# Kernel tuning notes

Hardware: AMD Instinct MI355X
Metric: run time of the kernel (lower is better)

## Reference

```python
import jax, jax.numpy as jnp
from jax import lax

D_MODEL = 2048
BATCH = 1
SEQ = 8192
DEPTH = 4

GRID_W = 64
CTX_LEN = 256
RMS_EPS = 1e-6
N_BRANCH = 3
BRANCH_WIDTH = D_MODEL // 2

A_HEAD_DIM = 64
A_HEADS = BRANCH_WIDTH // A_HEAD_DIM
A_WIDTH = A_HEADS * A_HEAD_DIM
LORA_W = 96
LORA_A = 96
LORA_G = 256
GN_EPS = 64e-5
RWKV_COLS = 3 * A_WIDTH + 2 * LORA_W + 2 * LORA_A + LORA_G

QK_NOPE = 128
QK_ROPE = 64
V_DIM = 128
B_HEADS = BRANCH_WIDTH // V_DIM
Q_LORA = 448
KV_LORA = 128
MLA_COLS = Q_LORA + KV_LORA + QK_ROPE
MLA_SCALE = (QK_NOPE + QK_ROPE) ** -0.5
ROPE_BASE = 10000.0

C_HEAD_DIM = 64
C_HEADS = BRANCH_WIDTH // C_HEAD_DIM
C_WIDTH = C_HEADS * C_HEAD_DIM
WIN_ROWS = 8
WIN_COLS = 16
NA_COLS = 3 * C_WIDTH
NA_SCALE = C_HEAD_DIM ** -0.5

GATE_COLS = N_BRANCH * D_MODEL
IN_COLS = RWKV_COLS + MLA_COLS + NA_COLS + GATE_COLS
D_FF = 4 * D_MODEL
Q_BLOCK = 128


def split_cols(u, sizes):
    out, start = [], 0
    for s in sizes:
        out.append(u[..., start:start + s])
        start += s
    return out


def rms_norm(x, g):
    xf = x.astype(jnp.float32)
    y = xf * lax.rsqrt(jnp.mean(xf * xf, axis=-1, keepdims=True) + RMS_EPS)
    return (y * g.astype(jnp.float32)).astype(x.dtype)


def modulate(h, shift, scale):
    return h * (1.0 + scale) + shift


def sq_relu_mlp(h, w1, w2):
    return jnp.square(jax.nn.relu(h @ w1)) @ w2


def axial_angles(seq):
    t = jnp.arange(seq)
    row = (t // GRID_W).astype(jnp.float32)
    col = (t % GRID_W).astype(jnp.float32)
    n_freq = QK_ROPE // 4
    inv = ROPE_BASE ** (-jnp.arange(n_freq, dtype=jnp.float32) / n_freq)
    return row[:, None] * inv[None, :], col[:, None] * inv[None, :]


def rotate_half(x, ang):
    n = x.shape[-1] // 2
    cos, sin = jnp.cos(ang).astype(x.dtype), jnp.sin(ang).astype(x.dtype)
    x1, x2 = x[..., :n], x[..., n:]
    return jnp.concatenate([x1 * cos - x2 * sin, x1 * sin + x2 * cos], axis=-1)


def rope_2d(x, ang_row, ang_col):
    h = QK_ROPE // 2
    return jnp.concatenate([rotate_half(x[..., :h], ang_row), rotate_half(x[..., h:], ang_col)], axis=-1)


def blocked_attention(q, k, v, scale):
    B, Tq, H, dq = q.shape
    nb = Tq // Q_BLOCK
    qb = jnp.moveaxis(q.reshape(B, nb, Q_BLOCK, H, dq), 1, 0)

    def one_block(qi):
        s = jnp.einsum("bqhd,bkhd->bhqk", qi, k).astype(jnp.float32) * scale
        p = jax.nn.softmax(s, axis=-1).astype(v.dtype)
        return jnp.einsum("bhqk,bkhd->bqhd", p, v)

    o = lax.map(one_block, qb)
    return jnp.moveaxis(o, 0, 1).reshape(B, Tq, H * v.shape[-1])


def dw_conv3(u, w):
    up = jnp.pad(u, ((0, 0), (1, 1), (0, 0)))
    return w[0] * up[:, :-2] + w[1] * up[:, 1:-1] + w[2] * up[:, 2:]


def heads_a(t):
    return t.reshape(*t.shape[:-1], A_HEADS, A_HEAD_DIM)


def rwkv_prepare(u, lp):
    B, T, _ = u.shape
    f32 = jnp.float32
    u = dw_conv3(u, lp["rwkv_conv"])
    r, k, v, wd, ad, gd = split_cols(u, (A_WIDTH, A_WIDTH, A_WIDTH, 2 * LORA_W, 2 * LORA_A, LORA_G))
    wd = wd.reshape(B, T, 2, LORA_W)
    ad = ad.reshape(B, T, 2, LORA_A)
    z = (lp["rwkv_w0"] + jnp.einsum("btzl,zlc->btzc", jnp.tanh(wd), lp["rwkv_w_up"])).astype(f32)
    decay = jnp.exp(-jnp.exp(-jax.nn.softplus(-z) - 0.5))
    a = jax.nn.sigmoid((lp["rwkv_a0"] + jnp.einsum("btzl,zlc->btzc", ad, lp["rwkv_a_up"])).astype(f32))
    kf = k.astype(f32)
    kk = heads_a(kf * lp["rwkv_k_k"].astype(f32))
    kk = kk / jnp.maximum(jnp.sqrt(jnp.sum(kk * kk, axis=-1, keepdims=True)), 1e-12)
    k_dir = kf[:, :, None, :] * (1.0 + (a - 1.0) * lp["rwkv_k_a"].astype(f32))
    return {"r": heads_a(r.astype(f32)), "k": heads_a(k_dir), "v": heads_a(v.astype(f32)),
            "kk": kk, "w": heads_a(decay), "a": heads_a(a), "gd": gd}


def rwkv7_scan(s0, p, d, reverse, with_outputs):
    w, k, a = p["w"][:, :, d], p["k"][:, :, d], p["a"][:, :, d]
    kk, v = p["kk"], p["v"]
    xs = (w, k, v, kk, kk * a) + ((p["r"],) if with_outputs else ())
    xs = tuple(jnp.moveaxis(t, 1, 0) for t in xs)

    def step(S, inp):
        w_t, k_t, v_t, kk_t, b_t = inp[:5]
        sa = jnp.einsum("bhvk,bhk->bhv", S, kk_t)
        S = S * w_t[:, :, None, :] - sa[..., None] * b_t[:, :, None, :] + v_t[..., None] * k_t[:, :, None, :]
        y = jnp.einsum("bhvk,bhk->bhv", S, inp[5]) if with_outputs else None
        return S, y

    s_fin, ys = lax.scan(step, s0, xs, reverse=reverse)
    return s_fin, (jnp.moveaxis(ys, 0, 1) if with_outputs else None)


def rwkv_readout(y, p, lp):
    B, T = y.shape[:2]
    mu = jnp.mean(y, axis=-1, keepdims=True)
    var = jnp.mean(jnp.square(y - mu), axis=-1, keepdims=True)
    yn = ((y - mu) * lax.rsqrt(var + GN_EPS)).reshape(B, T, A_WIDTH) * lp["rwkv_ln_g"] + lp["rwkv_ln_b"]
    k_mean = 0.5 * (p["k"][:, :, 0] + p["k"][:, :, 1])
    bonus = (jnp.sum(p["r"] * k_mean * lp["rwkv_r_k"], axis=-1, keepdims=True) * p["v"]).reshape(B, T, A_WIDTH)
    g = jax.nn.sigmoid(p["gd"]) @ lp["rwkv_g_up"]
    return (yn + bonus) * g


def rwkv_mixer(u, u_c, lp, need_ctx_out):
    p, pc = rwkv_prepare(u, lp), rwkv_prepare(u_c, lp)
    s0 = jnp.zeros((u.shape[0], A_HEADS, A_HEAD_DIM, A_HEAD_DIM), jnp.float32)
    ys, ys_c = [], []
    for d, reverse in enumerate((False, True)):
        s_ctx, y_c = rwkv7_scan(s0, pc, d, reverse, need_ctx_out)
        _, y_l = rwkv7_scan(s_ctx, p, d, reverse, True)
        ys.append(y_l)
        ys_c.append(y_c)
    out = rwkv_readout(ys[0] + ys[1], p, lp).astype(u.dtype)
    out_c = rwkv_readout(ys_c[0] + ys_c[1], pc, lp).astype(u.dtype) if need_ctx_out else None
    return out, out_c


def mla_queries(u, lp, ang_row, ang_col, rotate):
    B, T, _ = u.shape
    q = (rms_norm(u[..., :Q_LORA], lp["mla_q_norm_g"]) @ lp["mla_w_uq"]).reshape(B, T, B_HEADS, QK_NOPE + QK_ROPE)
    if rotate:
        q = jnp.concatenate([q[..., :QK_NOPE], rope_2d(q[..., QK_NOPE:], ang_row[:, None], ang_col[:, None])], axis=-1)
    return q


def mla_keys(u, lp, ang_row, ang_col, rotate):
    B, T, _ = u.shape
    _, kvd, kr = split_cols(u, (Q_LORA, KV_LORA, QK_ROPE))
    kv = (rms_norm(kvd, lp["mla_kv_norm_g"]) @ lp["mla_w_ukv"]).reshape(B, T, B_HEADS, QK_NOPE + V_DIM)
    k_pe = rope_2d(kr, ang_row, ang_col) if rotate else kr
    k = jnp.concatenate([kv[..., :QK_NOPE], jnp.broadcast_to(k_pe[:, :, None, :], (B, T, B_HEADS, QK_ROPE))], axis=-1)
    return k, kv[..., QK_NOPE:]


def mla_mixer(u, u_c, lp, ang_row, ang_col, need_ctx_out):
    k_c, v_c = mla_keys(u_c, lp, None, None, False)
    k_l, v_l = mla_keys(u, lp, ang_row, ang_col, True)
    q_l = mla_queries(u, lp, ang_row, ang_col, True)
    k_all = jnp.concatenate([k_c, k_l], axis=1)
    v_all = jnp.concatenate([v_c, v_l], axis=1)
    out = blocked_attention(q_l, k_all, v_all, MLA_SCALE)
    out_c = blocked_attention(mla_queries(u_c, lp, None, None, False), k_c, v_c, MLA_SCALE) if need_ctx_out else None
    return out, out_c


def na_mixer(u, u_c, rpb, need_ctx_out):
    B, T, _ = u.shape
    L = u_c.shape[1]
    rows = T // GRID_W
    wr = min(WIN_ROWS, rows)
    q, k, v = [t.reshape(B, rows, GRID_W, C_HEADS, C_HEAD_DIM) for t in split_cols(u, (C_WIDTH,) * 3)]
    qc, kc, vc = [t.reshape(B, L, C_HEADS, C_HEAD_DIM) for t in split_cols(u_c, (C_WIDTH,) * 3)]
    cols = jnp.arange(GRID_W)
    col_idx = jnp.clip(cols - WIN_COLS // 2, 0, GRID_W - WIN_COLS)[:, None] + jnp.arange(WIN_COLS)
    rpb_cols = rpb[:, :, col_idx - cols[:, None] + WIN_COLS - 1]
    n_win = wr * WIN_COLS

    def one_row(i):
        r0 = jnp.clip(i - wr // 2, 0, rows - wr)
        q_i = lax.dynamic_index_in_dim(q, i, axis=1, keepdims=False)
        k_win = lax.dynamic_slice_in_dim(k, r0, wr, axis=1)[:, :, col_idx]
        v_win = lax.dynamic_slice_in_dim(v, r0, wr, axis=1)[:, :, col_idx]
        bias = jnp.take(rpb_cols, r0 + jnp.arange(wr) - i + WIN_ROWS - 1, axis=1)
        s_win = (jnp.einsum("bqhd,brqchd->bhqrc", q_i, k_win).astype(jnp.float32) * NA_SCALE
                 + jnp.transpose(bias, (0, 2, 1, 3))[None].astype(jnp.float32))
        s_ctx = jnp.einsum("bqhd,bkhd->bhqk", q_i, kc).astype(jnp.float32) * NA_SCALE
        s = jnp.concatenate([s_win.reshape(B, C_HEADS, GRID_W, n_win), s_ctx], axis=-1)
        p = jax.nn.softmax(s, axis=-1).astype(v.dtype)
        p_win = p[..., :n_win].reshape(B, C_HEADS, GRID_W, wr, WIN_COLS)
        return (jnp.einsum("bhqrc,brqchd->bqhd", p_win, v_win)
                + jnp.einsum("bhqk,bkhd->bqhd", p[..., n_win:], vc))

    o = lax.map(one_row, jnp.arange(rows))
    out = jnp.moveaxis(o, 0, 1).reshape(B, T, C_WIDTH)
    out_c = blocked_attention(qc, kc, vc, NA_SCALE) if need_ctx_out else None
    return out, out_c


def merge_branches(ys, ug, w_branch, w_out):
    gates = jax.nn.sigmoid(ug.astype(jnp.float32)).astype(ug.dtype)
    merged = gates[..., :D_MODEL] * (ys[0] @ w_branch[0])
    for i in range(1, N_BRANCH):
        merged = merged + gates[..., i * D_MODEL:(i + 1) * D_MODEL] * (ys[i] @ w_branch[i])
    return merged @ w_out


def token_mixers(h, hc, lp, ang_row, ang_col, need_ctx_out):
    sizes = (RWKV_COLS, MLA_COLS, NA_COLS, GATE_COLS)
    ua, ub, uc, ug = split_cols(h @ lp["w_in"], sizes)
    ua_c, ub_c, uc_c, ug_c = split_cols(hc @ lp["w_in"], sizes)
    ya, ya_c = rwkv_mixer(ua, ua_c, lp, need_ctx_out)
    yb, yb_c = mla_mixer(ub, ub_c, lp, ang_row, ang_col, need_ctx_out)
    yc, yc_c = na_mixer(uc, uc_c, lp["na_rpb"], need_ctx_out)
    out = merge_branches((ya, yb, yc), ug, lp["w_branch"], lp["w_out"])
# ... rest of the reference not shown
```

## Files before the change

kernel.hip:

```cpp
#include <hip/hip_runtime.h>
#include <cstdio>
#include <cstdint>

#define LAS __attribute__((address_space(3)))
typedef unsigned short bf16_t;
typedef short bf16x8 __attribute__((ext_vector_type(8)));
typedef short bf16x4 __attribute__((ext_vector_type(4)));
typedef float f32x4 __attribute__((ext_vector_type(4)));
typedef float f32x2 __attribute__((ext_vector_type(2)));
typedef unsigned u32x4 __attribute__((ext_vector_type(4)));
typedef unsigned u32x2 __attribute__((ext_vector_type(2)));

constexpr int D = 2048, SEQ = 8192, CTXL = 256, MROWS = SEQ + CTXL, DEPTH = 4, GRIDW = 64;
constexpr int IN_COLS = 13568, RWKV_COLS = 3712, MLA_OFF = 3712, NA_OFF = 4352, GATE_OFF = 7424, DFF = 8192;
constexpr int AW = 1024;
constexpr int QLORA = 448, KVLORA = 128, QKROPE = 64, QKNOPE = 128, VDIM = 128, BHEADS = 8, QHD = 192;
constexpr float RMS_EPS = 1e-6f, GN_EPS = 64e-5f;
constexpr float LOG2E = 1.4426950408889634f;

constexpr size_t al256(size_t x) { return (x + 255) & ~(size_t)255; }
constexpr size_t WS_CTL = 0;
constexpr size_t CTL_BYTES = 65536;
constexpr size_t WS_MOD = WS_CTL + CTL_BYTES;
constexpr size_t WS_LBIAS = al256(WS_MOD + (size_t)DEPTH * 2 * 6 * D * 4);
// ... 520 lines not shown
            const float ang = pos * inv;
            rt[2 * i] = cosf(ang); rt[2 * i + 1] = sinf(ang);
        }
    }
    {
        float* lb = (float*)(ws + WS_LBIAS);
        for (int i = F.bid * NTHREADS + F.tid; i < DEPTH * 5 * AW; i += F.nb * NTHREADS) { const int l = i / (5 * AW), r = i % (5 * AW), grp = r / AW, c = r % AW;
            lb[i] = grp < 2 ? F.in[I_W0][((size_t)l * 2 + grp) * AW + c] : (grp < 4 ? F.in[I_A0][((size_t)l * 2 + grp - 2) * AW + c] : 0.f); }
        f32x4* X = (f32x4*)(ws + WS_X);
        const f32x4* x = (const f32x4*)F.in[I_X]; const f32x4* cx = (const f32x4*)F.in[I_CTX];
        const size_t n1 = (size_t)SEQ * D / 4, n2 = (size_t)CTXL * D / 4;
        for (size_t i = (size_t)F.bid * NTHREADS + F.tid; i < n1 + n2; i += (size_t)F.nb * NTHREADS) X[i] = (i < n1) ? x[i] : cx[i - n1];
        u32x4* z = (u32x4*)(ws + WS_LA); const size_t nz = (WS_KPE - WS_LA) / 16;
        for (size_t i = (size_t)F.bid * NTHREADS + F.tid; i < nz; i += (size_t)F.nb * NTHREADS) z[i] = __builtin_bit_cast(u32x4, zero4v());
    }
}

__device__ __forceinline__ void norm_phase(const Frame& F, int l, int which, const float* parts, int nparts) {
    float* X = (float*)(F.ws + WS_X); bf16_t* H = (bf16_t*)(F.ws + WS_H);
    const float* g = F.in[which ? I_NMLPG : I_NMIXG] + (size_t)l * D;
    const float* mod = (const float*)(F.ws + WS_MOD) + (size_t)l * 2 * 6 * D;
    f32x4 ga[8], sh[8];
#pragma unroll
    for (int i = 0; i < 8; ++i) { const int c = i * 256 + F.lane * 4; const float* m = mod + which * 3 * D;
        ga[i] = *(const f32x4*)(g + c) * (*(const f32x4*)(m + D + c) + 1.0f); sh[i] = *(const f32x4*)(m + c); }
    bool ctxp = false;
    const int row0 = F.bid * 8 + F.wave, rstep = F.nb * 8;
    f32x4 nx[8];
    if (row0 < MROWS) {
#pragma unroll
        for (int i = 0; i < 8; ++i) nx[i] = *(const f32x4*)(X + (size_t)row0 * D + i * 256 + F.lane * 4);
    }
    for (int row = row0; row < MROWS; row += rstep) {
        float* xr = X + (size_t)row * D;
        f32x4 v[8]; float ss = 0.f;
#pragma unroll
        for (int i = 0; i < 8; ++i) v[i] = nx[i];
        if (row + rstep < MROWS) {
#pragma unroll
            for (int i = 0; i < 8; ++i) nx[i] = *(const f32x4*)(xr + (size_t)rstep * D + i * 256 + F.lane * 4);
        }
        if (row >= SEQ) {
            if (!ctxp) { ctxp = true; const float* m = mod + 6 * D + which * 3 * D;
#pragma unroll
                for (int i = 0; i < 8; ++i) { const int c = i * 256 + F.lane * 4; ga[i] = *(const f32x4*)(g + c) * (*(const f32x4*)(m + D + c) + 1.0f); sh[i] = *(const f32x4*)(m + c); } }
            if (nparts > 0) {
                const float* pp = parts + (size_t)(row - SEQ) * D + F.lane * 4;
                for (int s = 0; s < nparts; ++s) {
#pragma unroll
                    for (int i = 0; i < 8; ++i) v[i] += *(const f32x4*)(pp + (size_t)s * CTXL * D + i * 256);
                }
#pragma unroll
                for (int i = 0; i < 8; ++i) *(f32x4*)(xr + i * 256 + F.lane * 4) = v[i];
            }
        }
#pragma unroll
        for (int i = 0; i < 8; ++i) ss += v[i][0] * v[i][0] + v[i][1] * v[i][1] + v[i][2] * v[i][2] + v[i][3] * v[i][3];
        ss = wave_sum(ss, F.lane);
        const float rstd = rsqrtf(ss * (1.0f / D) + RMS_EPS);
#pragma unroll
        for (int i = 0; i < 8; ++i) {
            const f32x4 h = (v[i] * rstd) * ga[i] + sh[i];
            u32x2 w; w.x = cvt_pk_bf16(h[0], h[1]); w.y = cvt_pk_bf16(h[2], h[3]);
            *(u32x2*)(H + (size_t)row * D + i * 256 + F.lane * 4) = w;
        }
    }
}

__device__ __forceinline__ void final_norm_phase(const Frame& F) {
    const float* X = (const float*)(F.ws + WS_X); const float* g = F.in[I_FNG];
    for (int row = F.bid * 8 + F.wave; row < SEQ; row += F.nb * 8) {
        const float* xr = X + (size_t)row * D;
        f32x4 v[8]; float ss = 0.f;
#pragma unroll
        for (int i = 0; i < 8; ++i) { v[i] = *(const f32x4*)(xr + i * 256 + F.lane * 4); ss += v[i][0] * v[i][0] + v[i][1] * v[i][1] + v[i][2] * v[i][2] + v[i][3] * v[i][3]; }
        ss = wave_sum(ss, F.lane);
        const float rstd = rsqrtf(ss * (1.0f / D) + RMS_EPS);
#pragma unroll
        for (int i = 0; i < 8; ++i) { const int c = i * 256 + F.lane * 4; *(f32x4*)(F.out + (size_t)row * D + c) = (v[i] * rstd) * *(const f32x4*)(g + c); }
    }
}

__device__ __forceinline__ void prep1_phase(const Frame& F, int l) {
    unsigned char* ws = F.ws;
    const bf16_t* U = (const bf16_t*)(ws + WS_U);
    float* Rf = (float*)(ws + WS_RF); float* Kf = (float*)(ws + WS_KF); float* Vf = (float*)(ws + WS_VF);
    bf16_t* LA = (bf16_t*)(ws + WS_LA); bf16_t* QL = (bf16_t*)(ws + WS_QL); bf16_t* KVL = (bf16_t*)(ws + WS_KVL); bf16_t* KC = (bf16_t*)(ws + WS_KC);
    const float* conv = F.in[I_CONV] + (size_t)l * 3 * RWKV_COLS;
    const float* qg = F.in[I_QNG] + (size_t)l * QLORA; const float* kvg = F.in[I_KVNG] + (size_t)l * KVLORA;
    const float* rope = (const float*)(ws + WS_ROPE);
    const u32x4 zero4 = __builtin_bit_cast(u32x4, zero4v());
    LAS float* cw = (LAS float*)F.lds;
    __syncthreads();
    for (int i = F.tid; i < 3 * RWKV_COLS / 4; i += NTHREADS) *(LAS f32x4*)(cw + 4 * i) = *(const f32x4*)(conv + 4 * i);
    __syncthreads();
    for (int row = F.bid * 8 + F.wave; row < MROWS; row += F.nb * 8) {
        const bool lat = row < SEQ; const int rr = lat ? row : row - SEQ, slen = lat ? SEQ : CTXL;
        const bool hp = rr > 0, hn = rr < slen - 1;
        const bf16_t* uc = U + (size_t)row * IN_COLS;
        u32x4 wc_[8], wp_[8], wn_[8];
#pragma unroll
        for (int it = 0; it < 8; ++it) {
            const int gi = it * 64 + F.lane, col = (gi < RWKV_COLS / 8 ? gi : 0) * 8;
            wc_[it] = *(const u32x4*)(uc + col);
            wp_[it] = hp ? *(const u32x4*)(uc - IN_COLS + col) : zero4;
            wn_[it] = hn ? *(const u32x4*)(uc + IN_COLS + col) : zero4;
        }
        asm volatile("" ::: "memory");
#pragma unroll
        for (int it = 0; it < 8; ++it) {
            const int gi = it * 64 + F.lane;
            if (gi < RWKV_COLS / 8) {
                const int col = gi * 8;
                float c[8], p[8], n[8], o[8]; unpack8(wc_[it], c); unpack8(wp_[it], p); unpack8(wn_[it], n);
                const f32x4 k0a = *(const LAS f32x4*)(cw + col), k0b = *(const LAS f32x4*)(cw + col + 4);
                const f32x4 k1a = *(const LAS f32x4*)(cw + RWKV_COLS + col), k1b = *(const LAS f32x4*)(cw + RWKV_COLS + col + 4);
                const f32x4 k2a = *(const LAS f32x4*)(cw + 2 * RWKV_COLS + col), k2b = *(const LAS f32x4*)(cw + 2 * RWKV_COLS + col + 4);
#pragma unroll
                for (int j = 0; j < 4; ++j) { o[j] = k0a[j] * p[j] + k1a[j] * c[j] + k2a[j] * n[j]; o[4 + j] = k0b[j] * p[4 + j] + k1b[j] * c[4 + j] + k2b[j] * n[4 + j]; }
                if (it < 6) {
                    float* dst = (it < 2 ? Rf : (it < 4 ? Kf : Vf)) + (size_t)row * AW + (it & 1) * 512 + F.lane * 8;
                    *(f32x4*)dst = (f32x4){o[0], o[1], o[2], o[3]}; *(f32x4*)(dst + 4) = (f32x4){o[4], o[5], o[6], o[7]};
                } else if (col < 3264) {
                    const int d = (col - 3072) >= 96 ? 1 : 0, cc = (col - 3072) - 96 * d;
#pragma unroll
                    for (int j = 0; j < 8; ++j) o[j] = tanhf(o[j]);
                    *(u32x4*)(LA + ((size_t)d * MROWS + row) * 256 + cc) = pack8(o);
                } else if (col < 3456) {
                    const int d = (col - 3264) >= 96 ? 1 : 0, cc = (col - 3264) - 96 * d;
                    *(u32x4*)(LA + ((size_t)(2 + d) * MROWS + row) * 256 + cc) = pack8(o);
                } else {
#pragma unroll
                    for (int j = 0; j < 8; ++j) o[j] = sigmoidf_(o[j]);
                    *(u32x4*)(LA + ((size_t)4 * MROWS + row) * 256 + (col - 3456)) = pack8(o);
                }
            }
        }
        {
            float x[8]; float ss = 0.f;
            if (F.lane < 56) { unpack8(*(const u32x4*)(uc + MLA_OFF + F.lane * 8), x);
#pragma unroll
                for (int j = 0; j < 8; ++j) ss += x[j] * x[j]; }
            ss = wave_sum(ss, F.lane);
            const float rstd = rsqrtf(ss * (1.0f / QLORA) + RMS_EPS);
            if (F.lane < 56) {
#pragma unroll
                for (int j = 0; j < 8; ++j) x[j] = x[j] * rstd * qg[F.lane * 8 + j];
                *(u32x4*)(QL + (size_t)row * 512 + F.lane * 8) = pack8(x);
            }
            float y[8]; float s2 = 0.f;
            if (F.lane < 16) { unpack8(*(const u32x4*)(uc + MLA_OFF + QLORA + F.lane * 8), y);
#pragma unroll
                for (int j = 0; j < 8; ++j) s2 += y[j] * y[j]; }
            s2 = wave_sum(s2, F.lane);
            const float rstd2 = rsqrtf(s2 * (1.0f / KVLORA) + RMS_EPS);
            if (F.lane < 16) {
#pragma unroll
                for (int j = 0; j < 8; ++j) y[j] = y[j] * rstd2 * kvg[F.lane * 8 + j];
                *(u32x4*)(KVL + (size_t)row * 256 + F.lane * 8) = pack8(y);
            }
        }
        {
            const float xv = bf2f(uc[MLA_OFF + QLORA + KVLORA + F.lane]);
            const float pv = shx(xv, 16, F.lane);
            float o = xv;
            if (lat) {
                const int ai = (F.lane < 32 ? 0 : 16) + (F.lane & 15);
                const float cs = rope[((size_t)row * 32 + ai) * 2], sn = rope[((size_t)row * 32 + ai) * 2 + 1];
                o = ((F.lane & 16) == 0) ? (xv * cs - pv * sn) : (pv * sn + xv * cs);
            }
            const bf16_t ob = f2bf(o);
#pragma unroll
            for (int hh = 0; hh < 8; ++hh) KC[(size_t)row * 1536 + hh * 192 + 128 + F.lane] = ob;
        }
    }
}

constexpr int SC_TC = 32;
constexpr int SC_STEP_FLOATS = 6 * 64;
constexpr int SC_BUF_BYTES = SC_TC * SC_STEP_FLOATS * 4;
constexpr int SC_CS_OFF = 2 * SC_BUF_BYTES;
constexpr int SC_Y_OFF = SC_CS_OFF + 2 * SC_TC * 2 * 4;

__device__ __forceinline__ float dpp_allsum16(float x) {
    x += __int_as_float(__builtin_amdgcn_update_dpp(0, __float_as_int(x), 0xB1, 0xF, 0xF, true));
    x += __int_as_float(__builtin_amdgcn_update_dpp(0, __float_as_int(x), 0x4E, 0xF, 0xF, true));
    x += __int_as_float(__builtin_amdgcn_update_dpp(0, __float_as_int(x), 0x141, 0xF, 0xF, true));
    x += __int_as_float(__builtin_amdgcn_update_dpp(0, __float_as_int(x), 0x140, 0xF, 0xF, true));
    return x;
}

__device__ __forceinline__ int scan_row(int dir, int s) {
    if (dir == 0) return s < CTXL ? SEQ + s : s - CTXL;
    return s < CTXL ? SEQ + (CTXL - 1) - s : (SEQ - 1) - (s - CTXL);
}

__device__ __forceinline__ void readout_phase(const Frame& F, int l) {
    unsigned char* ws = F.ws;
    const float* Rf = (const float*)(ws + WS_RF); const float* Kf = (const float*)(ws + WS_KF); const float* Vf = (const float*)(ws + WS_VF);
    const float* A0 = (const float*)(ws + WS_AD); const float* A1 = A0 + (size_t)MROWS * AW;
    const float* Y0 = (const float*)(ws + WS_Y); const float* Y1 = Y0 + (size_t)MROWS * AW;
    const float* G = (const float*)(ws + WS_G);
    bf16_t* YC = (bf16_t*)(ws + WS_YCAT);
    const float* lng = F.in[I_LNG] + (size_t)l * AW; const float* lnb = F.in[I_LNB] + (size_t)l * AW;
    const float* ka = F.in[I_KA] + (size_t)l * AW; const float* rk = F.in[I_RK] + (size_t)l * AW;
    for (int it = F.bid * 8 + F.wave; it < MROWS * 16; it += F.nb * 8) {
        const int row = it >> 4, head = it & 15, c = head * 64 + F.lane;
        const size_t o = (size_t)row * AW + c;
        const float y = Y0[o] + Y1[o];
        const float mu = wave_sum(y, F.lane) * (1.0f / 64.0f);
        const float dv = y - mu;
        const float var = wave_sum(dv * dv, F.lane) * (1.0f / 64.0f);
        const float yn = dv * rsqrtf(var + GN_EPS) * lng[c] + lnb[c];
        const float k = Kf[o], kac = ka[c];
        const float kmean = 0.5f * (k * (1.0f + (sigmoidf_(A0[o]) - 1.0f) * kac) + k * (1.0f + (sigmoidf_(A1[o]) - 1.0f) * kac));
        const float bsum = wave_sum(Rf[o] * kmean * rk[c], F.lane);
        const float outv = (yn + bsum * Vf[o]) * G[o];
        YC[(size_t)row * 3072 + c] = f2bf(outv);
    }
}

constexpr float NEG_BIG = -1.0e30f;
__device__ __forceinline__ float fexp2(float x) { return __builtin_amdgcn_exp2f(x); }
__device__ __forceinline__ bf16x8 tr_pair(const LAS unsigned char* p0, const LAS unsigned char* p1) {
    const bf16x4 a = __builtin_amdgcn_ds_read_tr16_b64_v4i16((LAS bf16x4*)p0), b = __builtin_amdgcn_ds_read_tr16_b64_v4i16((LAS bf16x4*)p1);
    return (bf16x8){a[0], a[1], a[2], a[3], b[0], b[1], b[2], b[3]};
}
template <int NKS> __device__ __forceinline__ void sm_update(f32x4 (&s)[NKS], float& m, float& l, float& alpha, int lane, float sc) {
    float mx = fmaxf(fmaxf(s[0][0], s[0][1]), fmaxf(s[0][2], s[0][3]));
#pragma unroll
    for (int k = 1; k < NKS; ++k) mx = fmaxf(fmaxf(mx, s[k][0]), fmaxf(fmaxf(s[k][1], s[k][2]), s[k][3]));
    mx = rows_max(mx);
    const float mn = fmaxf(m, mx * sc); alpha = fexp2(m - mn); m = mn;
    float sum = 0.f;
#pragma unroll
    for (int k = 0; k < NKS; ++k) {
#pragma unroll
        for (int j = 0; j < 4; ++j) { const float p = fexp2(__builtin_fmaf(s[k][j], sc, -mn)); s[k][j] = p; sum += p; } }
    l = l * alpha + sum;
}
__device__ __forceinline__ bf16x8 pack_p(const f32x4 a, const f32x4 b) {
    u32x4 w; w.x = cvt_pk_bf16(a[0], a[1]); w.y = cvt_pk_bf16(a[2], a[3]); w.z = cvt_pk_bf16(b[0], b[1]); w.w = cvt_pk_bf16(b[2], b[3]);
    return __builtin_bit_cast(bf16x8, w);
}

typedef float f32x16 __attribute__((ext_vector_type(16)));
constexpr int MA_KSTR = 400, MA_VSTR = 288, MA_KBUF = 64 * MA_KSTR, MA_VBUF = 64 * MA_VSTR;
constexpr int MA_K_OFF = 0, MA_V_OFF = 3 * MA_KBUF;
static_assert(MA_V_OFF + 3 * MA_VBUF <= LDS_BAR_OFF - 64, "MLA LDS map");
#define MFMA32(a, b, c) __builtin_amdgcn_mfma_f32_32x32x16_bf16(a, b, c, 0, 0, 0)

__device__ __forceinline__ void mla_unit(const Frame& F, int h, int q0, int key0, int ntiles) {
    unsigned char* ws = F.ws;
    const bf16_t* Q = (const bf16_t*)(ws + WS_Q); const bf16_t* KC = (const bf16_t*)(ws + WS_KC); const bf16_t* VC = (const bf16_t*)(ws + WS_VC);
    const float* rope = (const float*)(ws + WS_ROPE);
    bf16_t* YC = (bf16_t*)(ws + WS_YCAT);
    const int ql = F.lane & 31, hh = F.lane >> 5, qr = q0 + F.wave * 32 + ql;
    constexpr float SC = 0.07216878364870322f * LOG2E;
    bf16x8 Qf[12];
    {
        const bf16_t* qp = Q + (size_t)qr * 1536 + h * QHD;
#pragma unroll
        for (int ks = 0; ks < 8; ++ks) Qf[ks] = *(const bf16x8*)(qp + 16 * ks + 8 * hh);
#pragma unroll
        for (int ks = 8; ks < 12; ++ks) {
            const int d0 = 16 * ks + 8 * hh;
            const u32x4 own = *(const u32x4*)(qp + d0);
            if (qr < SEQ) {
                const u32x4 par = *(const u32x4*)(qp + d0 + ((ks & 1) ? -16 : 16));
                float xo[8], xp[8], o[8]; unpack8(own, xo); unpack8(par, xp);
                const float* rp = rope + ((size_t)qr * 32 + ((ks - 8) >> 1) * 16 + 8 * hh) * 2;
#pragma unroll
                for (int j = 0; j < 8; ++j) { const float cs = rp[2 * j], sn = rp[2 * j + 1]; o[j] = (ks & 1) ? (xp[j] * sn + xo[j] * cs) : (xo[j] * cs - xp[j] * sn); }
                Qf[ks] = __builtin_bit_cast(bf16x8, pack8(o));
            } else Qf[ks] = __builtin_bit_cast(bf16x8, own);
        }
    }
    f32x16 O[4];
#pragma unroll
    for (int dt = 0; dt < 4; ++dt) { const f32x4 z = zero4v();
#pragma unroll
        for (int r = 0; r < 16; ++r) O[dt][r] = z[r & 3]; }
    float m = NEG_BIG, l = 0.f;
    unsigned ko[4], vo[3];
#pragma unroll
    for (int i = 0; i < 4; ++i) { const int sl = ((i < 3) ? (F.wave + 8 * i) : 24) * 64 + F.lane, key = sl / 25, part = sl - key * 25;
        ko[i] = (unsigned)((key0 + key) * 1536 + h * 192 + ((part < 24) ? part : 0) * 8) * 2u; }
#pragma unroll
    for (int i = 0; i < 3; ++i) { const int sl = ((i < 2) ? (F.wave + 8 * i) : (16 + (F.wave & 1))) * 64 + F.lane, key = sl / 18, part = sl - key * 18;
        vo[i] = (unsigned)((key0 + key) * 1024 + h * 128 + ((part < 16) ? part : 0) * 8) * 2u; }
    const __amdgpu_buffer_rsrc_t rK = __builtin_amdgcn_make_buffer_rsrc((void*)KC, 0, 0x7ffffff0, 0x00020000), rV = __builtin_amdgcn_make_buffer_rsrc((void*)VC, 0, 0x7ffffff0, 0x00020000);
#define MLA_DMA(t_, slot_) do { const int ks_ = (t_) * (64 * 1536 * 2), vs_ = (t_) * (64 * 1024 * 2); \
        LAS unsigned char* kb_ = F.lds + MA_K_OFF + (slot_) * MA_KBUF; LAS unsigned char* vb_ = F.lds + MA_V_OFF + (slot_) * MA_VBUF; \
        _Pragma("unroll") for (int i = 0; i < 3; ++i) __builtin_amdgcn_raw_ptr_buffer_load_lds(rK, (LAS void*)(kb_ + (F.wave + 8 * i) * 1024), 16, ko[i], ks_, 0, 0); \
        if (F.wave == 6) __builtin_amdgcn_raw_ptr_buffer_load_lds(rK, (LAS void*)(kb_ + 24 * 1024), 16, ko[3], ks_, 0, 0); \
        _Pragma("unroll") for (int i = 0; i < 2; ++i) __builtin_amdgcn_raw_ptr_buffer_load_lds(rV, (LAS void*)(vb_ + (F.wave + 8 * i) * 1024), 16, vo[i], vs_, 0, 0); \
        if (F.wave == 4 || F.wave == 5) __builtin_amdgcn_raw_ptr_buffer_load_lds(rV, (LAS void*)(vb_ + (16 + (F.wave & 1)) * 1024), 16, vo[2], vs_, 0, 0); } while (0)
    __syncthreads();
    MLA_DMA(0, 0); MLA_DMA(1, 1);
    asm volatile("s_waitcnt vmcnt(0)" ::: "memory");
    lds_barrier();
    const int krd = ql * MA_KSTR + 16 * hh;
    const int vrd = (4 * hh + ((F.lane & 15) >> 2)) * MA_VSTR + (((F.lane >> 4) & 1) * 16 + (F.lane & 3) * 4) * 2;
    int sc = 0, sn2 = 2;
    for (int t = 0; t < ntiles; ++t) {
        if (t + 2 < ntiles) MLA_DMA(t + 2, sn2);
        const LAS unsigned char* kb = F.lds + MA_K_OFF + sc * MA_KBUF;
        const LAS unsigned char* vb = F.lds + MA_V_OFF + sc * MA_VBUF;
        f32x16 s[2];
#pragma unroll
        for (int kt = 0; kt < 2; ++kt) {
            { const f32x4 z = zero4v();
#pragma unroll
              for (int r = 0; r < 16; ++r) s[kt][r] = z[r & 3]; }
#pragma unroll
            for (int ks = 0; ks < 12; ++ks) { const bf16x8 kf = *(const LAS bf16x8*)(kb + krd + kt * 32 * MA_KSTR + ks * 32); s[kt] = MFMA32(kf, Qf[ks], s[kt]); }
        }
        float mx = fmaxf(fmaxf(s[0][0], s[0][1]), s[0][2]);
#pragma unroll
        for (int kt = 0; kt < 2; ++kt)
#pragma unroll
            for (int r = 0; r < 16; ++r) mx = fmaxf(mx, s[kt][r]);
        { const auto q2 = __builtin_amdgcn_permlane32_swap(__float_as_uint(mx), __float_as_uint(mx), false, false); mx = fmaxf(__uint_as_float(q2[0]), __uint_as_float(q2[1])); }
        const float mn = fmaxf(m, mx * SC), alpha = fexp2(m - mn); m = mn;
        float sum = 0.f;
#pragma unroll
        for (int kt = 0; kt < 2; ++kt)
#pragma unroll
            for (int r = 0; r < 16; ++r) { const float p = fexp2(__builtin_fmaf(s[kt][r], SC, -mn)); s[kt][r] = p; sum += p; }
        l = l * alpha + sum;
        if (__builtin_amdgcn_ballot_w64(alpha != 1.0f) != 0ull) {
#pragma unroll
            for (int dt = 0; dt < 4; ++dt) O[dt] = O[dt] * alpha; }
        bf16x8 Pf[2][2];
#pragma unroll
        for (int kt = 0; kt < 2; ++kt)
#pragma unroll
            for (int s2 = 0; s2 < 2; ++s2) { u32x4 w; w.x = cvt_pk_bf16(s[kt][8 * s2], s[kt][8 * s2 + 1]); w.y = cvt_pk_bf16(s[kt][8 * s2 + 2], s[kt][8 * s2 + 3]);
                w.z = cvt_pk_bf16(s[kt][8 * s2 + 4], s[kt][8 * s2 + 5]); w.w = cvt_pk_bf16(s[kt][8 * s2 + 6], s[kt][8 * s2 + 7]); Pf[kt][s2] = __builtin_bit_cast(bf16x8, w); }
#pragma unroll
        for (int kt = 0; kt < 2; ++kt)
#pragma unroll
            for (int s2 = 0; s2 < 2; ++s2)
#pragma unroll
                for (int dt = 0; dt < 4; ++dt) { const LAS unsigned char* vp = vb + vrd + (32 * kt + 16 * s2) * MA_VSTR + dt * 64;
                    const bf16x8 vf = tr_pair(vp, vp + 8 * MA_VSTR);
                    O[dt] = MFMA32(vf, Pf[kt][s2], O[dt]); }
        if (t + 2 < ntiles) { if (F.wave >= 4 && F.wave <= 6) asm volatile("s_waitcnt vmcnt(6)" ::: "memory"); else asm volatile("s_waitcnt vmcnt(5)" ::: "memory"); }
        else asm volatile("s_waitcnt vmcnt(0)" ::: "memory");
        lds_barrier();
        sc = (sc == 2) ? 0 : sc + 1; sn2 = (sn2 == 2) ? 0 : sn2 + 1;
    }
#undef MLA_DMA
    {
        float lt = l;
        { const auto q2 = __builtin_amdgcn_permlane32_swap(__float_as_uint(lt), __float_as_uint(lt), false, false); lt = __uint_as_float(q2[0]) + __uint_as_float(q2[1]); }
        const float inv = 1.0f / lt;
        bf16_t* op = YC + (size_t)qr * 3072 + 1024 + h * VDIM + 4 * hh;
#pragma unroll
        for (int dt = 0; dt < 4; ++dt)
#pragma unroll
            for (int rg = 0; rg < 4; ++rg) { u32x2 w; w.x = cvt_pk_bf16(O[dt][4 * rg] * inv, O[dt][4 * rg + 1] * inv); w.y = cvt_pk_bf16(O[dt][4 * rg + 2] * inv, O[dt][4 * rg + 3] * inv);
                *(u32x2*)(op + 32 * dt + 8 * rg) = w; }
    }
}

constexpr int NA_KSTR = 288, NA_VSTR = 288, NA_KBUF = 64 * NA_KSTR, NA_VBUF = 64 * NA_VSTR;
constexpr int NA_K_OFF = 0, NA_V_OFF = 3 * NA_KBUF, NA_RPB_OFF = NA_V_OFF + 3 * NA_VBUF;
static_assert(NA_RPB_OFF + 4096 <= LDS_BAR_OFF - 64, "NA LDS map");

__device__ __forceinline__ void na_unit(const Frame& F, int l, int gi, int hp) {
    unsigned char* ws = F.ws;
    const bf16_t* U = (const bf16_t*)(ws + WS_U);
    bf16_t* YC = (bf16_t*)(ws + WS_YCAT);
    const int qi = F.lane & 15, g = F.lane >> 4, g4 = F.wave & 3, hh = F.wave >> 2, h = hp * 2 + hh;
    const bool lat = gi < 128;
    const int r0 = lat ? min(max(gi - 4, 0), 120) : 0;
    const int np = lat ? 12 : 4;
    const int qr = (lat ? gi * 64 : SEQ + (gi - 128) * 64) + 16 * g4 + qi;
    constexpr float SC = 0.125f * LOG2E;
    bf16x8 Qf[2];
#pragma unroll
    for (int kk = 0; kk < 2; ++kk) Qf[kk] = *(const bf16x8*)(U + (size_t)qr * IN_COLS + NA_OFF + h * 64 + 32 * kk + 8 * g);
    f32x4 O[4];
#pragma unroll
    for (int dt = 0; dt < 4; ++dt) O[dt] = zero4v();
    float m = NEG_BIG, lsum = 0.f;
    unsigned ko[3], vo[3];
#pragma unroll
    for (int i = 0; i < 3; ++i) { const int sl = ((i < 2) ? (F.wave + 8 * i) : (16 + (F.wave & 1))) * 64 + F.lane, key = sl / 18, part = sl - key * 18;
        const unsigned e = (unsigned)(key * IN_COLS + NA_OFF + hp * 128 + ((part < 16) ? part : 0) * 8);
        ko[i] = (e + 1024u) * 2u; vo[i] = (e + 2048u) * 2u; }
    const __amdgpu_buffer_rsrc_t rU = __builtin_amdgcn_make_buffer_rsrc((void*)U, 0, 0x7ffffff0, 0x00020000);
#define NA_PIECE_ROW(p) ((lat && (p) < 8) ? (r0 + (p)) * 64 : SEQ + ((p) - (lat ? 8 : 0)) * 64)
#define NA_DMA(p_, slot_) do { const int so_ = NA_PIECE_ROW(p_) * (IN_COLS * 2); \
        LAS unsigned char* kb_ = F.lds + NA_K_OFF + (slot_) * NA_KBUF; LAS unsigned char* vb_ = F.lds + NA_V_OFF + (slot_) * NA_VBUF; \
        _Pragma("unroll") for (int i = 0; i < 2; ++i) { __builtin_amdgcn_raw_ptr_buffer_load_lds(rU, (LAS void*)(kb_ + (F.wave + 8 * i) * 1024), 16, ko[i], so_, 0, 0); \
            __builtin_amdgcn_raw_ptr_buffer_load_lds(rU, (LAS void*)(vb_ + (F.wave + 8 * i) * 1024), 16, vo[i], so_, 0, 0); } \
        if (F.wave < 2) { __builtin_amdgcn_raw_ptr_buffer_load_lds(rU, (LAS void*)(kb_ + (16 + F.wave) * 1024), 16, ko[2], so_, 0, 0); \
            __builtin_amdgcn_raw_ptr_buffer_load_lds(rU, (LAS void*)(vb_ + (16 + F.wave) * 1024), 16, vo[2], so_, 0, 0); } } while (0)
    __syncthreads();
    if (lat) { LAS float* rp = (LAS float*)(F.lds + NA_RPB_OFF); const float* src = F.in[I_RPB] + ((size_t)l * 16 + hp * 2) * 465;
        for (int i = F.tid; i < 930; i += NTHREADS) rp[i] = src[i] * LOG2E; }
    NA_DMA(0, 0); NA_DMA(1, 1);
    asm volatile("s_waitcnt vmcnt(0)" ::: "memory");
    lds_barrier();
    const int c0 = (g4 == 0) ? 0 : (g4 == 1 ? 8 : (g4 == 2 ? 24 : 32));
    const int qc = 16 * g4 + qi, cs_ = min(max(qc - 8, 0), 48);
    const int krd = qi * NA_KSTR + hh * 128 + 16 * g;
    const int vrd = (4 * g + (qi >> 2)) * NA_VSTR + hh * 128 + (qi & 3) * 8;
    const LAS float* rpb = (const LAS float*)(F.lds + NA_RPB_OFF) + hh * 465;
    int sc = 0, sn2 = 2;
    for (int p = 0; p < np; ++p) {
        if (p + 2 < np) NA_DMA(p + 2, sn2);
        const LAS unsigned char* kb = F.lds + NA_K_OFF + sc * NA_KBUF;
        const LAS unsigned char* vb = F.lds + NA_V_OFF + sc * NA_VBUF;
        const bool win = lat && p < 8;
        const int ntl = win ? 1 : 2;
        for (int tl = 0; tl < ntl; ++tl) {
            const int kbase = win ? c0 : tl * 32;
            f32x4 s[2];
#pragma unroll
            for (int ks = 0; ks < 2; ++ks) {
                s[ks] = zero4v();
#pragma unroll
                for (int kk = 0; kk < 2; ++kk) {
                    const bf16x8 kf = *(const LAS bf16x8*)(kb + krd + (kbase + ks * 16) * NA_KSTR + kk * 64);
                    s[ks] = __builtin_amdgcn_mfma_f32_16x16x32_bf16(kf, Qf[kk], s[ks], 0, 0, 0);
                }
            }
            if (win) {
                const int dr = (r0 + p) - gi + 7;
#pragma unroll
                for (int ks = 0; ks < 2; ++ks)
#pragma unroll
                    for (int j = 0; j < 4; ++j) {
                        const int cc = c0 + 16 * ks + 4 * g + j, rel = cc - cs_;
                        const bool valid = (rel >= 0) && (rel < 16);
                        const int bi = min(max(cc - qc + 15, 0), 30);
                        const float bias = rpb[dr * 31 + bi];
                        s[ks][j] = valid ? (s[ks][j] * SC + bias) : NEG_BIG;
                    }
            } else {
#pragma unroll
                for (int ks = 0; ks < 2; ++ks) s[ks] = s[ks] * SC;
            }
            float alpha; sm_update<2>(s, m, lsum, alpha, F.lane, 1.0f);
#pragma unroll
            for (int dt = 0; dt < 4; ++dt) O[dt] = O[dt] * alpha;
            const bf16x8 P = pack_p(s[0], s[1]);
#pragma unroll
            for (int dt = 0; dt < 4; ++dt) {
                const LAS unsigned char* vp = vb + vrd + kbase * NA_VSTR + dt * 32;
                const bf16x8 vf = tr_pair(vp, vp + 16 * NA_VSTR);
                O[dt] = __builtin_amdgcn_mfma_f32_16x16x32_bf16(vf, P, O[dt], 0, 0, 0);
            }
        }
        if (p + 2 < np) { if (F.wave < 2) asm volatile("s_waitcnt vmcnt(6)" ::: "memory"); else asm volatile("s_waitcnt vmcnt(4)" ::: "memory"); }
        else asm volatile("s_waitcnt vmcnt(0)" ::: "memory");
        lds_barrier();
        sc = (sc == 2) ? 0 : sc + 1; sn2 = (sn2 == 2) ? 0 : sn2 + 1;
    }
#undef NA_DMA
#undef NA_PIECE_ROW
    const float lt = rows_sum(lsum);
    const float inv = 1.0f / lt;
    bf16_t* op = YC + (size_t)qr * 3072 + 2048 + h * 64 + 4 * g;
#pragma unroll
    for (int dt = 0; dt < 4; ++dt) { const f32x4 o = O[dt] * inv; u32x2 w; w.x = cvt_pk_bf16(o[0], o[1]); w.y = cvt_pk_bf16(o[2], o[3]); *(u32x2*)(op + dt * 16) = w; }
}

__device__ __forceinline__ void attn_phase(const Frame& F, int l, int flags) {
    if (!(flags & 2)) {
        for (int u = F.bid; u < 256; u += F.nb) mla_unit(F, u & 7, (u >> 3) * 256, 0, MROWS / 64);
        for (int v = F.nb - 1 - F.bid; v < 8; v += F.nb) mla_unit(F, v, SEQ, SEQ, CTXL / 64);
    }
    if (!(flags & 4)) {
        unsigned* q = (unsigned*)(F.ws + WS_CTL) + 8192 + l * 64;
        volatile LAS unsigned* slot = (volatile LAS unsigned*)(F.lds + LDS_BAR_OFF - 64);
        for (;;) {
            __syncthreads();
            if (F.tid == 0) *slot = __hip_atomic_fetch_add(q, 1u, __ATOMIC_RELAXED, __HIP_MEMORY_SCOPE_AGENT);
            __syncthreads();
            const int u = (int)*slot;
            if (u >= 1056) break;
            na_unit(F, l, u >> 3, u & 7);
        }
    }
}

constexpr int CH_NCH = MROWS / 64;
constexpr int CH_NTASK = 32 * CH_NCH;
constexpr int CS = 144;
constexpr int CF = 68;
constexpr int CIMG = 64 * CS;
constexpr int O_KT = 0, O_RT = CIMG, O_BH = 2 * CIMG, O_KH = 3 * CIMG, O_V = 4 * CIMG, O_BB = 5 * CIMG  , O_KB = 6 * CIMG  ,
              O_AAK = 7 * CIMG  , O_ARB = 8 * CIMG, O_ARK = 9 * CIMG, O_T = 10 * CIMG, O_AF = 11 * CIMG, O_TF = O_AF + 64 * CF * 4, O_TOT = O_TF + 64 * CF * 4,
              O_GL = O_TOT + 8 * 64 * 4, O_CHEND = O_GL + 256;
static_assert(O_CHEND <= LDS_BAR_OFF, "chunk LDS map");

__device__ __forceinline__ bf16x8 ch_rowread(const LAS unsigned char* img, int tile, int ks, int qi, int g) {
    return *(const LAS bf16x8*)(img + (16 * tile + qi) * CS + (32 * ks + 8 * g) * 2);
}
__device__ __forceinline__ bf16x8 ch_trread(const LAS unsigned char* img, int tile, int ks, int qi, int g) {
    const LAS unsigned char* p = img + (32 * ks + 8 * g + (qi >> 2)) * CS + (16 * tile + 4 * (qi & 3)) * 2;
    return tr_pair(p, p + 4 * CS);
}
__device__ __forceinline__ void ch_store_bf16(LAS unsigned char* img, int tr, int tc, int qi, int g, const f32x4 v) {
#pragma unroll
    for (int jj = 0; jj < 4; ++jj) *(LAS bf16_t*)(img + (16 * tr + 4 * g + jj) * CS + (16 * tc + qi) * 2) = f2bf(v[jj]);
}
#define MFMA_BF(a, b, c) __builtin_amdgcn_mfma_f32_16x16x32_bf16(a, b, c, 0, 0, 0)
#define MFMA_F32(a, b, c) __builtin_amdgcn_mfma_f32_16x16x4f32(a, b, c, 0, 0, 0)

__device__ __forceinline__ void rwkvA_phase(const Frame& F, int l) {
    unsigned char* ws = F.ws;
    const float* Rf = (const float*)(ws + WS_RF); const float* Kf = (const float*)(ws + WS_KF); const float* Vf = (const float*)(ws + WS_VF);
    float* MN = (float*)(ws + WS_MN); bf16_t* RY = (bf16_t*)(ws + WS_RY);
    const int qi = F.lane & 15, g = F.lane >> 4, tr = F.wave >> 1, tcb = (F.wave & 1) * 2;
    LAS unsigned char* L = F.lds;
    LAS float* Af = (LAS float*)(L + O_AF); LAS float* Tf = (LAS float*)(L + O_TF); LAS float* tot = (LAS float*)(L + O_TOT); LAS float* gL = (LAS float*)(L + O_GL);
    float pk_[8], pv_[8], pr_[8], pza_[8], pzw_[8];
#define RA_LOAD(task_) do { const int hd_ = (task_) / CH_NCH, c_ = (task_) - hd_ * CH_NCH, dir_ = hd_ & 1; \
        const size_t o0_ = (size_t)scan_row(dir_, c_ * 64 + F.wave * 8) * AW + (hd_ >> 1) * 64 + F.lane; const int ds_ = dir_ ? -AW : AW;        \
        const float* kp_ = Kf + o0_; const float* vp_ = Vf + o0_; const float* rp_ = Rf + o0_; \
        const float* zw_ = (const float*)(ws + WS_WD) + (size_t)dir_ * MROWS * AW + o0_; const float* za_ = (const float*)(ws + WS_AD) + (size_t)dir_ * MROWS * AW + o0_; \
        _Pragma("unroll") for (int e = 0; e < 8; ++e) { pk_[e] = kp_[e * ds_]; pv_[e] = vp_[e * ds_]; pr_[e] = rp_[e * ds_]; pza_[e] = za_[e * ds_]; pzw_[e] = zw_[e * ds_]; } } while (0)
    if (F.bid < CH_NTASK) RA_LOAD(F.bid);
    for (int task = F.bid; task < CH_NTASK; task += F.nb) {
        const f32x4 z4 = zero4v();
        const int hd = task / CH_NCH, c = task - hd * CH_NCH, head = hd >> 1, dir = hd & 1;
        const int ch = head * 64 + F.lane;
        const float kkc = F.in[I_KK][(size_t)l * AW + ch], kac = F.in[I_KA][(size_t)l * AW + ch];
        {
            float kk_[8], b_[8], kd_[8], r_[8], lw_[8], cl_[8];
            float run = 0.f;
#pragma unroll
            for (int e = 0; e < 8; ++e) {
                const int i = F.wave * 8 + e;
                const float k = pk_[e], a = sigmoidf_(pza_[e]);
                lw_[e] = -0.6065306597126334f * sigmoidf_(pzw_[e]);
                r_[e] = pr_[e];
                const float kkr = k * kkc;
                const float nrm = sqrtf(wave_sum(kkr * kkr, F.lane));
                kk_[e] = kkr * __builtin_amdgcn_rcpf(fmaxf(nrm, 1e-12f));
                b_[e] = kk_[e] * a;
                kd_[e] = k * (1.0f + (a - 1.0f) * kac);
                run += lw_[e]; cl_[e] = run;
                *(LAS bf16_t*)(L + O_V + i * CS + F.lane * 2) = f2bf(pv_[e]);
            }
            if (task + F.nb < CH_NTASK) RA_LOAD(task + F.nb);
            tot[F.wave * 64 + F.lane] = run;
            lds_barrier();
            float off = 0.f, all = 0.f;
#pragma unroll
            for (int w = 0; w < 8; ++w) { const float t = tot[w * 64 + F.lane]; all += t; off += (w < F.wave) ? t : 0.f; }
            if (F.wave == 0) gL[F.lane] = __expf(all);
#pragma unroll
            for (int e = 0; e < 8; ++e) {
                const int i = F.wave * 8 + e;
                const float cum = off + cl_[e], cumm = cum - lw_[e];
                const float ec = __expf(cum), em = __expf(cumm), ei = __expf(-cum), eh = __expf(all - cum);
                const int o = i * CS + F.lane * 2;
                *(LAS bf16_t*)(L + O_KT + o) = f2bf(kk_[e] * em);
                *(LAS bf16_t*)(L + O_RT + o) = f2bf(r_[e] * ec);
                *(LAS bf16_t*)(L + O_BB + o) = f2bf(b_[e] * ei);
                *(LAS bf16_t*)(L + O_KB + o) = f2bf(kd_[e] * ei);
                *(LAS bf16_t*)(L + O_BH + o) = f2bf(b_[e] * eh);
                *(LAS bf16_t*)(L + O_KH + o) = f2bf(kd_[e] * eh);
            }
        }
        lds_barrier();
        {
            f32x4 ab[2] = {z4, z4}, ak[2] = {z4, z4}, rb[2] = {z4, z4}, rk[2] = {z4, z4};
#pragma unroll
            for (int ks = 0; ks < 2; ++ks) {
                const bf16x8 aK = ch_rowread(L + O_KT, tr, ks, qi, g), aR = ch_rowread(L + O_RT, tr, ks, qi, g);
#pragma unroll
                for (int t = 0; t < 2; ++t) {
                    const bf16x8 bB = ch_rowread(L + O_BB, tcb + t, ks, qi, g), bK = ch_rowread(L + O_KB, tcb + t, ks, qi, g);
                    ab[t] = MFMA_BF(aK, bB, ab[t]); ak[t] = MFMA_BF(aK, bK, ak[t]); rb[t] = MFMA_BF(aR, bB, rb[t]); rk[t] = MFMA_BF(aR, bK, rk[t]);
                }
            }
#pragma unroll
            for (int t = 0; t < 2; ++t) {
                const int col = 16 * (tcb + t) + qi;
#pragma unroll
                for (int jj = 0; jj < 4; ++jj) {
                    const int row = 16 * tr + 4 * g + jj;
                    const bool lo = col < row, le = col <= row;
                    Af[row * CF + col] = lo ? ab[t][jj] : 0.f;
                    ak[t][jj] = lo ? ak[t][jj] : 0.f; rb[t][jj] = le ? rb[t][jj] : 0.f; rk[t][jj] = le ? rk[t][jj] : 0.f;
                }
                ch_store_bf16(L + O_AAK, tr, tcb + t, qi, g, ak[t]); ch_store_bf16(L + O_ARB, tr, tcb + t, qi, g, rb[t]); ch_store_bf16(L + O_ARK, tr, tcb + t, qi, g, rk[t]);
            }
        }
        lds_barrier();
        if (F.wave == 0) {
            float t[16];
#pragma unroll
            for (int i = 0; i < 16; ++i) {
                float acc = (i == qi) ? 1.f : 0.f;
                f32x4 ar[4];
#pragma unroll
                for (int q = 0; q < (i + 3) / 4; ++q) ar[q] = *(const LAS f32x4*)(Af + (16 * g + i) * CF + 16 * g + 4 * q);
#pragma unroll
                for (int j = 0; j < i; ++j) acc -= ar[j >> 2][j & 3] * t[j];
                t[i] = acc;
            }
#pragma unroll
            for (int i = 0; i < 16; ++i) Tf[(16 * g + i) * CF + 16 * g + qi] = t[i];
        }
        lds_barrier();
#pragma unroll 1
        for (int d = 1; d < 4; ++d) {
            if (F.wave < 4 - d) {
                const int bp = F.wave, b = bp + d;
                f32x4 X = z4;
                for (int bb = bp; bb < b; ++bb) {
#pragma unroll
                    for (int s = 0; s < 4; ++s) X = MFMA_F32(Af[(16 * b + qi) * CF + 16 * bb + 4 * s + g], Tf[(16 * bb + 4 * s + g) * CF + 16 * bp + qi], X);
                }
                f32x4 R = z4;
#pragma unroll
                for (int s = 0; s < 4; ++s) R = MFMA_F32(Tf[(16 * b + qi) * CF + 16 * b + 4 * g + s], X[s], R);
#pragma unroll
                for (int jj = 0; jj < 4; ++jj) Tf[(16 * b + 4 * g + jj) * CF + 16 * bp + qi] = -R[jj];
            }
            lds_barrier();
        }
        for (int idx = F.tid; idx < 4096; idx += NTHREADS) { const int row = idx >> 6, col = idx & 63;
            *(LAS bf16_t*)(L + O_T + row * CS + col * 2) = f2bf(((col >> 4) > (row >> 4)) ? 0.f : Tf[row * CF + col]); }
        lds_barrier();
        {
            f32x4 av[2] = {z4, z4}, p[2] = {z4, z4};
#pragma unroll
            for (int ks = 0; ks < 2; ++ks) {
                const bf16x8 aA = ch_rowread(L + O_AAK, tr, ks, qi, g), aT = ch_rowread(L + O_T, tr, ks, qi, g);
#pragma unroll
                for (int t = 0; t < 2; ++t) { av[t] = MFMA_BF(aA, ch_trread(L + O_V, tcb + t, ks, qi, g), av[t]); p[t] = MFMA_BF(aT, ch_trread(L + O_KT, tcb + t, ks, qi, g), p[t]); }
            }
#pragma unroll
            for (int t = 0; t < 2; ++t) { ch_store_bf16(L + O_BB, tr, tcb + t, qi, g, av[t]); ch_store_bf16(L + O_KB, tr, tcb + t, qi, g, p[t]); }
        }
        lds_barrier();
        {
            f32x4 q[2] = {z4, z4};
#pragma unroll
            for (int ks = 0; ks < 2; ++ks) {
                const bf16x8 aT = ch_rowread(L + O_T, tr, ks, qi, g);
#pragma unroll
                for (int t = 0; t < 2; ++t) q[t] = MFMA_BF(aT, ch_trread(L + O_BB, tcb + t, ks, qi, g), q[t]);
            }
#pragma unroll
            for (int t = 0; t < 2; ++t) ch_store_bf16(L + O_AAK, tr, tcb + t, qi, g, q[t]);
// ... 363 lines not shown
```

Baseline: 9.366 ms.

## Software-pipeline MLA attention: overlap next tile QK^T with current softmax

Restructures the MLA flash-attention tile loop so that the QK^T MFMAs for tile t+1 are interleaved, under sched_barrier, with the max/exp/rescale softmax work for tile t, before the PV MFMAs. K fragments are register-prefetched two steps ahead, and the loop is unrolled by two to ping-pong the score accumulators. The aim is to hide the softmax VALU latency behind matrix-core work. In exchange it drops the ballot-based skip of O rescaling, waits with vmcnt(0) each step (shallower DMA prefetch), and computes one extra wasted QK tile at the end.

```diff
diff --git a/kernel.hip b/kernel.hip
--- a/kernel.hip
+++ b/kernel.hip
@@ -846,55 +846,50 @@
     lds_barrier();
     const int krd = ql * MA_KSTR + 16 * hh;
     const int vrd = (4 * hh + ((F.lane & 15) >> 2)) * MA_VSTR + (((F.lane >> 4) & 1) * 16 + (F.lane & 3) * 4) * 2;
-    int sc = 0, sn2 = 2;
-    for (int t = 0; t < ntiles; ++t) {
-        if (t + 2 < ntiles) MLA_DMA(t + 2, sn2);
-        const LAS unsigned char* kb = F.lds + MA_K_OFF + sc * MA_KBUF;
-        const LAS unsigned char* vb = F.lds + MA_V_OFF + sc * MA_VBUF;
-        f32x16 s[2];
-#pragma unroll
-        for (int kt = 0; kt < 2; ++kt) {
-            { const f32x4 z = zero4v();
-#pragma unroll
-              for (int r = 0; r < 16; ++r) s[kt][r] = z[r & 3]; }
-#pragma unroll
-            for (int ks = 0; ks < 12; ++ks) { const bf16x8 kf = *(const LAS bf16x8*)(kb + krd + kt * 32 * MA_KSTR + ks * 32); s[kt] = MFMA32(kf, Qf[ks], s[kt]); }
-        }
-        float mx = fmaxf(fmaxf(s[0][0], s[0][1]), s[0][2]);
-#pragma unroll
-        for (int kt = 0; kt < 2; ++kt)
-#pragma unroll
-            for (int r = 0; r < 16; ++r) mx = fmaxf(mx, s[kt][r]);
-        { const auto q2 = __builtin_amdgcn_permlane32_swap(__float_as_uint(mx), __float_as_uint(mx), false, false); mx = fmaxf(__uint_as_float(q2[0]), __uint_as_float(q2[1])); }
-        const float mn = fmaxf(m, mx * SC), alpha = fexp2(m - mn); m = mn;
-        float sum = 0.f;
-#pragma unroll
-        for (int kt = 0; kt < 2; ++kt)
-#pragma unroll
-            for (int r = 0; r < 16; ++r) { const float p = fexp2(__builtin_fmaf(s[kt][r], SC, -mn)); s[kt][r] = p; sum += p; }
-        l = l * alpha + sum;
-        if (__builtin_amdgcn_ballot_w64(alpha != 1.0f) != 0ull) {
-#pragma unroll
-            for (int dt = 0; dt < 4; ++dt) O[dt] = O[dt] * alpha; }
-        bf16x8 Pf[2][2];
-#pragma unroll
-        for (int kt = 0; kt < 2; ++kt)
-#pragma unroll
-            for (int s2 = 0; s2 < 2; ++s2) { u32x4 w; w.x = cvt_pk_bf16(s[kt][8 * s2], s[kt][8 * s2 + 1]); w.y = cvt_pk_bf16(s[kt][8 * s2 + 2], s[kt][8 * s2 + 3]);
-                w.z = cvt_pk_bf16(s[kt][8 * s2 + 4], s[kt][8 * s2 + 5]); w.w = cvt_pk_bf16(s[kt][8 * s2 + 6], s[kt][8 * s2 + 7]); Pf[kt][s2] = __builtin_bit_cast(bf16x8, w); }
-#pragma unroll
-        for (int kt = 0; kt < 2; ++kt)
-#pragma unroll
-            for (int s2 = 0; s2 < 2; ++s2)
-#pragma unroll
-                for (int dt = 0; dt < 4; ++dt) { const LAS unsigned char* vp = vb + vrd + (32 * kt + 16 * s2) * MA_VSTR + dt * 64;
-                    const bf16x8 vf = tr_pair(vp, vp + 8 * MA_VSTR);
-                    O[dt] = MFMA32(vf, Pf[kt][s2], O[dt]); }
-        if (t + 2 < ntiles) { if (F.wave >= 4 && F.wave <= 6) asm volatile("s_waitcnt vmcnt(6)" ::: "memory"); else asm volatile("s_waitcnt vmcnt(5)" ::: "memory"); }
-        else asm volatile("s_waitcnt vmcnt(0)" ::: "memory");
-        lds_barrier();
-        sc = (sc == 2) ? 0 : sc + 1; sn2 = (sn2 == 2) ? 0 : sn2 + 1;
-    }
+    f32x16 sA[2], sB[2];
+    {   const LAS unsigned char* kb = F.lds + MA_K_OFF + krd;
+#pragma unroll
+        for (int kt = 0; kt < 2; ++kt) { { const f32x4 z = zero4v();
+#pragma unroll
+            for (int r = 0; r < 16; ++r) sA[kt][r] = z[r & 3]; }
+#pragma unroll
+            for (int ks = 0; ks < 12; ++ks) { const bf16x8 kf = *(const LAS bf16x8*)(kb + kt * 32 * MA_KSTR + ks * 32); sA[kt] = MFMA32(kf, Qf[ks], sA[kt]); } } }
+    int c0 = 0, c1 = 1, c2 = 2;
+    static_assert(((SEQ + CTXL) / 64) % 2 == 0, "tile loop is unrolled by two");
+#define MLA_KOFF(i_) (((i_) / 12) * 32 * MA_KSTR + ((i_) % 12) * 32)
+#define MLA_STEP(s, sn, t) do { \
+        if ((t) + 2 < ntiles) MLA_DMA((t) + 2, c2); \
+        const LAS unsigned char* kb = F.lds + MA_K_OFF + c1 * MA_KBUF + krd; \
+        const LAS unsigned char* vb = F.lds + MA_V_OFF + c0 * MA_VBUF + vrd; \
+        bf16x8 kq[3]; kq[0] = *(const LAS bf16x8*)(kb + MLA_KOFF(0)); kq[1] = *(const LAS bf16x8*)(kb + MLA_KOFF(1)); \
+        f32x16 zc; { const f32x4 z = zero4v(); _Pragma("unroll") for (int r = 0; r < 16; ++r) zc[r] = z[r & 3]; } \
+        float mx = s[0][0], mn = 0.f, alpha = 1.f, sum = 0.f; \
+        u32x4 Pw[2][2]; \
+        _Pragma("unroll") for (int i = 0; i < 24; ++i) { \
+            if (i + 2 < 24) kq[(i + 2) % 3] = *(const LAS bf16x8*)(kb + MLA_KOFF(i + 2)); \
+            sn[i / 12] = MFMA32(kq[i % 3], Qf[i % 12], (i % 12 == 0) ? zc : sn[i / 12]);                      \
+            if (i < 4) { _Pragma("unroll") for (int r = 0; r < 8; ++r) mx = fmaxf(mx, s[i >> 1][8 * (i & 1) + r]); } \
+            else if (i == 4) { const auto q2 = __builtin_amdgcn_permlane32_swap(__float_as_uint(mx), __float_as_uint(mx), false, false); mx = fmaxf(__uint_as_float(q2[0]), __uint_as_float(q2[1])); \
+                mn = fmaxf(m, mx * SC); alpha = fexp2(m - mn); m = mn; } \
+            else if (i < 21) { const int j = i - 5, kt = j >> 3, r0 = 2 * (j & 7); \
+                const float p0 = fexp2(__builtin_fmaf(s[kt][r0], SC, -mn)), p1 = fexp2(__builtin_fmaf(s[kt][r0 + 1], SC, -mn)); sum += p0 + p1; \
+                Pw[kt][(j & 7) >> 2][j & 3] = cvt_pk_bf16(p0, p1); \
+                _Pragma("unroll") for (int r = 0; r < 4; ++r) O[j >> 2][4 * (j & 3) + r] *= alpha; } \
+            else if (i == 21) { l = l * alpha + sum; asm volatile("" : "+v"(l)); } \
+            __builtin_amdgcn_sched_barrier(0); \
+        } \
+          \
+        _Pragma("unroll") for (int kt = 0; kt < 2; ++kt) \
+            _Pragma("unroll") for (int s2 = 0; s2 < 2; ++s2) \
+                _Pragma("unroll") for (int dt = 0; dt < 4; ++dt) { const LAS unsigned char* vp = vb + (32 * kt + 16 * s2) * MA_VSTR + dt * 64; \
+                    const bf16x8 vf = tr_pair(vp, vp + 8 * MA_VSTR); \
+                    O[dt] = MFMA32(vf, __builtin_bit_cast(bf16x8, Pw[kt][s2]), O[dt]); } \
+        asm volatile("s_waitcnt vmcnt(0)" ::: "memory");                                         \
+        lds_barrier(); \
+        { const int x = c0; c0 = c1; c1 = c2; c2 = x; } } while (0)
+    for (int t = 0; t < ntiles; t += 2) { MLA_STEP(sA, sB, t); MLA_STEP(sB, sA, t + 1); }
+#undef MLA_STEP
+#undef MLA_KOFF
 #undef MLA_DMA
     {
         float lt = l;
```

Result: no change. 9.340 ms (-0.3%).
